# Kernel optimization log

Hardware: AMD Instinct MI355X
Metric: run time of the kernel (lower is better)

## Reference

```python
"""Two layers of a chunk-causal hybrid streaming-encoder trunk with parallel head groups.

Each layer has two sub-layers.
1. Token-mixing sub-layer. The input goes through pre-RMSNorm and adaLN shift/scale from c, then ONE combined input projection. Its columns are partitioned among three head groups:
   A) RWKV-7 time mixing (4 heads x 64; data-dependent decay, vector-valued delta-rule state),
   B) differential attention (4 heads; two softmax maps per head with learned lambda, QK-norm, ALiBi, block-causal chunk mask),
   C) Conformer convolution module (GLU -> causal depthwise conv width 31 -> LayerNorm -> swish, 256 channels).
   The group outputs are concatenated (256 + 512 + 256 = D_MODEL) and passed through ONE output projection, then added to the residual with an adaLN gate.
2. Channel-mixing sub-layer: pre-RMSNorm, adaLN modulation, squared-ReLU MLP (4 * D_MODEL hidden), gated residual.

Inputs:  x (BATCH, SEQ, D_MODEL), c (BATCH, D_MODEL), per-layer parameters stacked on a leading DEPTH axis.
Output:  (BATCH, SEQ, D_MODEL).
"""
import math
import jax, jax.numpy as jnp
from jax import lax

D_MODEL = 1024
BATCH = 16
SEQ = 2048
DEPTH = 2

CHUNK = 64
Q_BLOCK = 128

D_MIX = D_MODEL
A_HEADS = 4
A_HEAD_DIM = 64
A_WIDTH = A_HEADS * A_HEAD_DIM
DECAY_LORA = 64
ICLR_LORA = 64
GATE_LORA = 128
A_COLS = 3 * A_WIDTH + DECAY_LORA + ICLR_LORA + GATE_LORA
B_HEADS = 4
B_QK_DIM = 64
B_V_DIM = 2 * B_QK_DIM
B_WIDTH = B_HEADS * B_V_DIM
B_QK_COLS = B_HEADS * 2 * B_QK_DIM
B_COLS = 2 * B_QK_COLS + B_WIDTH
C_WIDTH = D_MIX - A_WIDTH - B_WIDTH
CONV_WIDTH = 31
C_COLS = 2 * C_WIDTH
N_IN = A_COLS + B_COLS + C_COLS
D_FF = 4 * D_MODEL
RMS_EPS = 1e-6
LN_EPS = 1e-5
LNX_EPS = 64e-5
NEG_INF = -1e30


def rms_norm(x, g, eps=RMS_EPS):
    xf = x.astype(jnp.float32)
    y = xf * lax.rsqrt(jnp.mean(xf * xf, axis=-1, keepdims=True) + eps)
    return (y * g.astype(jnp.float32)).astype(x.dtype)


def layer_norm(x, w, b, eps):
    xf = x.astype(jnp.float32)
    mu = jnp.mean(xf, axis=-1, keepdims=True)
    var = jnp.mean(jnp.square(xf - mu), axis=-1, keepdims=True)
    y = (xf - mu) * lax.rsqrt(var + eps)
    return (y * w.astype(jnp.float32) + b.astype(jnp.float32)).astype(x.dtype)


def alibi_slopes(n_heads):
    return jnp.asarray([2.0 ** (-8.0 * (h + 1) / n_heads) for h in range(n_heads)], dtype=jnp.float32)


def rwkv7_mix(p_a, mu, w0, w2, a0, a2, g2, k_k, k_a, r_k, lnx_w, lnx_b):
    '''RWKV-7 time mixing on group-A columns p_a (B, T, A_COLS) -> (B, T, A_WIDTH).'''
    bsz, t_len, _ = p_a.shape
    prev = jnp.pad(p_a[:, :-1], ((0, 0), (1, 0), (0, 0)))
    p_a = p_a + mu * (prev - p_a)
    r, k, v, dw, da, dg = jnp.split(
        p_a, [A_WIDTH, 2 * A_WIDTH, 3 * A_WIDTH, 3 * A_WIDTH + DECAY_LORA,
              3 * A_WIDTH + DECAY_LORA + ICLR_LORA], axis=-1)
    w = -jax.nn.softplus(-(w0 + jnp.tanh(dw) @ w2)) - 0.5
    decay = jnp.exp(-jnp.exp(w.astype(jnp.float32)))
    a = jax.nn.sigmoid(a0 + da @ a2)
    g = jax.nn.sigmoid(dg) @ g2
    hs = (bsz, t_len, A_HEADS, A_HEAD_DIM)
    kk = (k * k_k).astype(jnp.float32).reshape(hs)
    kk = kk / jnp.maximum(jnp.linalg.norm(kk, axis=-1, keepdims=True), 1e-12)
    k = k * (1.0 + (a - 1.0) * k_a)
    rh = r.astype(jnp.float32).reshape(hs)
    kh = k.astype(jnp.float32).reshape(hs)
    vh = v.astype(jnp.float32).reshape(hs)
    ah = a.astype(jnp.float32).reshape(hs)
    wh = decay.reshape(hs)

    def step(state, inp):
        r_t, w_t, k_t, v_t, kk_t, a_t = inp
        sa = jnp.einsum('bhij,bhj->bhi', state, -kk_t)
        state = (state * w_t[:, :, None, :]
                 + sa[..., None] * (kk_t * a_t)[:, :, None, :]
                 + v_t[..., None] * k_t[:, :, None, :])
        y_t = jnp.einsum('bhij,bhj->bhi', state, r_t)
        return state, y_t

    xs = tuple(jnp.moveaxis(arr, 1, 0) for arr in (rh, wh, kh, vh, kk, ah))
    s0 = jnp.zeros((bsz, A_HEADS, A_HEAD_DIM, A_HEAD_DIM), jnp.float32)
    _, ys = lax.scan(step, s0, xs)
    y = jnp.moveaxis(ys, 0, 1)
    y = layer_norm(y, lnx_w.reshape(A_HEADS, A_HEAD_DIM), lnx_b.reshape(A_HEADS, A_HEAD_DIM), LNX_EPS)
    bonus = jnp.sum(rh * kh * r_k.astype(jnp.float32), axis=-1, keepdims=True) * vh
    out = (y + bonus).reshape(bsz, t_len, A_WIDTH).astype(p_a.dtype) * g
    return out


def diff_attention(p_b, q_norm_g, k_norm_g, lq1, lk1, lq2, lk2, subln_g, lambda_init):
    '''Differential attention on group-B columns p_b (B, T, B_COLS) -> (B, T, B_WIDTH).'''
    bsz, t_len, _ = p_b.shape
    q, k, v = jnp.split(p_b, [B_QK_COLS, 2 * B_QK_COLS], axis=-1)
    q = q.reshape(bsz, t_len, B_HEADS, 2, B_QK_DIM)
    k = k.reshape(bsz, t_len, B_HEADS, 2, B_QK_DIM)
    v = v.reshape(bsz, t_len, B_HEADS, B_V_DIM).astype(jnp.float32)
    q = rms_norm(q, q_norm_g) * (B_QK_DIM ** -0.5)
    k = rms_norm(k, k_norm_g)
    lam = (jnp.exp(jnp.sum(lq1.astype(jnp.float32) * lk1.astype(jnp.float32)))
           - jnp.exp(jnp.sum(lq2.astype(jnp.float32) * lk2.astype(jnp.float32))) + lambda_init)
    slopes = alibi_slopes(B_HEADS)[:, None, None, None]
    outs = []
    for blk in range(t_len // Q_BLOCK):
        q0 = blk * Q_BLOCK
        k_end = q0 + Q_BLOCK
        tq = jnp.arange(q0, k_end)
        tk = jnp.arange(k_end)
        s = jnp.einsum('bqhcd,bkhcd->bhcqk', q[:, q0:k_end], k[:, :k_end]).astype(jnp.float32)
        dist = jnp.abs(tq[:, None] - tk[None, :]).astype(jnp.float32)
        s = s - slopes * dist
        allowed = (tk[None, :] // CHUNK) <= (tq[:, None] // CHUNK)
        s = jnp.where(allowed, s, NEG_INF)
        p = jax.nn.softmax(s, axis=-1)
        attn = p[:, :, 0] - lam * p[:, :, 1]
        outs.append(jnp.einsum('bhqk,bkhe->bqhe', attn, v[:, :k_end]))
    o = jnp.concatenate(outs, axis=1)
    o = rms_norm(o, subln_g) * (1.0 - lambda_init)
    return o.reshape(bsz, t_len, B_WIDTH).astype(p_b.dtype)


def conformer_conv(p_c, conv_w, conv_b, ln_w, ln_b):
    '''Conformer conv module on group-C columns p_c (B, T, C_COLS) -> (B, T, C_WIDTH).'''
    a, b = jnp.split(p_c, 2, axis=-1)
    h = a * jax.nn.sigmoid(b)
    h = lax.conv_general_dilated(
        h, conv_w[:, None, :], window_strides=(1,), padding=[(CONV_WIDTH - 1, 0)],
        dimension_numbers=('NWC', 'WIO', 'NWC'), feature_group_count=C_WIDTH) + conv_b
    h = layer_norm(h, ln_w, ln_b, LN_EPS)
    return jax.nn.silu(h)


def setup_inputs(seed: int = 0) -> dict:
    key = jax.random.key(seed)
    ks = iter(jax.random.split(key, 40))

    def nrm(shape, scale):
        return jax.random.normal(next(ks), shape, jnp.float32) * scale

    def near_one(shape, noise=0.05):
        return 1.0 + nrm(shape, noise)

    L = DEPTH
    return {
        'x': nrm((BATCH, SEQ, D_MODEL), 1.0),
        'c': nrm((BATCH, D_MODEL), 1.0),
        'ada_w': nrm((L, D_MODEL, 6 * D_MODEL), 0.5 * D_MODEL ** -0.5),
        'ada_b': nrm((L, 6 * D_MODEL), 0.01),
        'norm1_g': near_one((L, D_MODEL)),
        'w_in': nrm((L, D_MODEL, N_IN), D_MODEL ** -0.5),
        'tshift_mu': jax.random.uniform(next(ks), (L, A_COLS), jnp.float32),
        'decay_w0': jax.random.uniform(next(ks), (L, A_WIDTH), jnp.float32, minval=-6.0, maxval=-1.0),
        'decay_w2': nrm((L, DECAY_LORA, A_WIDTH), 0.1 * DECAY_LORA ** -0.5),
        'iclr_a0': nrm((L, A_WIDTH), 0.1),
        'iclr_a2': nrm((L, ICLR_LORA, A_WIDTH), 0.5 * ICLR_LORA ** -0.5),
        'gate_g2': nrm((L, GATE_LORA, A_WIDTH), GATE_LORA ** -0.5),
        'k_k': 0.85 + nrm((L, A_WIDTH), 0.05),
        'k_a': near_one((L, A_WIDTH)),
        'r_k': nrm((L, A_HEADS, A_HEAD_DIM), 0.1),
        'lnx_w': near_one((L, A_WIDTH)),
        'lnx_b': nrm((L, A_WIDTH), 0.01),
        'q_norm_g': near_one((L, B_QK_DIM)),
        'k_norm_g': near_one((L, B_QK_DIM)),
        'lambda_q1': nrm((L, B_QK_DIM), 0.1),
        'lambda_k1': nrm((L, B_QK_DIM), 0.1),
        'lambda_q2': nrm((L, B_QK_DIM), 0.1),
        'lambda_k2': nrm((L, B_QK_DIM), 0.1),
        'subln_g': near_one((L, B_V_DIM)),
        'conv_w': nrm((L, CONV_WIDTH, C_WIDTH), CONV_WIDTH ** -0.5),
        'conv_b': nrm((L, C_WIDTH), 0.01),
        'conv_ln_w': near_one((L, C_WIDTH)),
        'conv_ln_b': nrm((L, C_WIDTH), 0.01),
        'w_out': nrm((L, D_MIX, D_MODEL), D_MIX ** -0.5),
        'norm2_g': near_one((L, D_MODEL)),
        'mlp_w1': nrm((L, D_MODEL, D_FF), D_MODEL ** -0.5),
        'mlp_w2': nrm((L, D_FF, D_MODEL), D_FF ** -0.5),
    }


def reference(x, c, ada_w, ada_b, norm1_g, w_in, tshift_mu, decay_w0, decay_w2, iclr_a0,
              iclr_a2, gate_g2, k_k, k_a, r_k, lnx_w, lnx_b, q_norm_g, k_norm_g,
              lambda_q1, lambda_k1, lambda_q2, lambda_k2, subln_g, conv_w, conv_b,
              conv_ln_w, conv_ln_b, w_out, norm2_g, mlp_w1, mlp_w2):
    cond = jax.nn.silu(c)
    for i in range(DEPTH):
        mod = cond @ ada_w[i] + ada_b[i]
        sh1, sc1, g1, sh2, sc2, g2 = [m[:, None, :] for m in jnp.split(mod, 6, axis=-1)]
        lambda_init = 0.8 - 0.6 * math.exp(-0.3 * i)

        h = rms_norm(x, norm1_g[i]) * (1.0 + sc1) + sh1
        proj = h @ w_in[i]
        p_a, p_b, p_c = jnp.split(proj, [A_COLS, A_COLS + B_COLS], axis=-1)
        y_a = rwkv7_mix(p_a, tshift_mu[i], decay_w0[i], decay_w2[i], iclr_a0[i], iclr_a2[i],
                        gate_g2[i], k_k[i], k_a[i], r_k[i], lnx_w[i], lnx_b[i])
        y_b = diff_attention(p_b, q_norm_g[i], k_norm_g[i], lambda_q1[i], lambda_k1[i],
                             lambda_q2[i], lambda_k2[i], subln_g[i], lambda_init)
        y_c = conformer_conv(p_c, conv_w[i], conv_b[i], conv_ln_w[i], conv_ln_b[i])
        y = jnp.concatenate([y_a, y_b, y_c], axis=-1) @ w_out[i]
        x = x + g1 * y

        h = rms_norm(x, norm2_g[i]) * (1.0 + sc2) + sh2
        f = jnp.square(jax.nn.relu(h @ mlp_w1[i])) @ mlp_w2[i]
        x = x + g2 * f
    return x
```

## Files before the change

kernel.hip:

```cpp
#include <hip/hip_runtime.h>
#include <hip/hip_cooperative_groups.h>
#include <hip/hip_fp16.h>
#include <cstdio>
#include <cstdint>
namespace cg = cooperative_groups;
namespace pg8 {
#define PG8_LAS __attribute__((address_space(3)))
typedef unsigned short bf16_t;
typedef short bf16x8 __attribute__((ext_vector_type(8)));
typedef float f32x4 __attribute__((ext_vector_type(4)));
typedef unsigned u32x4 __attribute__((ext_vector_type(4)));
constexpr int BM = 256, BK = 64, HALF = 128, HTB = HALF * BK * 2  , STAGE_BYTES = 8 * HTB, NXCD = 8, WGM = 8;

__host__ __device__ __forceinline__ int lds_byte(int r, int c) { const int st = (r >> 4) * 2 + (c >> 5), rr = r & 15, cc = c & 31, ob = rr * 64 + cc * 2; return st * 1024 + (ob ^ (((ob >> 9) & 1) << 5)); }
__host__ __device__ __forceinline__ void stage_rc(int b, int& R, int& C) { const int st = b / 1024, sb = b % 1024, swz = sb ^ (((sb >> 9) & 1) << 5); R = (st >> 1) * 16 + swz / 64; C = (st & 1) * 32 + (swz % 64) / 2; }
__host__ __device__ __forceinline__ int perm32(int rho) { const int n = rho >> 4, i = rho & 15; return 8 * (i >> 2) + 4 * n + (i & 3); }

struct Unit { int pm, pn; };
struct Gemm { const bf16_t* A; const bf16_t* Bt; int M, N, K; };

struct StaticOrder {
    int nM, nN, nwg, G, c;
    __host__ __device__ void init(int M, int N, int G_, int c_) { nM = M / BM; nN = N / BM; nwg = nM * nN; G = G_; c = c_; }
    __host__ __device__ bool next(int i, Unit& u) const {
// ... 659 lines not shown
#pragma unroll
    for (int nt = 0; nt < 8; ++nt) { O[0][nt] = mfma16(vf0[nt], A0, O[0][nt]); O[1][nt] = mfma16(vf0[nt], B0, O[1][nt]); }
#pragma unroll
    for (int nt = 0; nt < 8; ++nt) { O[0][nt] = mfma16(vf1[nt], A1, O[0][nt]); O[1][nt] = mfma16(vf1[nt], B1, O[1][nt]); }
}
__device__ __forceinline__ void attn_unit(const Args& a, int l, float lam, float one_m_li, float bsh, int b, int h, int p, unsigned char* lds, int tid, int wave, int lane) {
    asm volatile("" : "+v"(tid), "+v"(lane));
    const bf16* P = (const bf16*)(a.ws + WS_P); const bf16* VT = (const bf16*)(a.ws + WS_VT); bf16* Y = (bf16*)(a.ws + WS_Y);
    bf16* L0 = (bf16*)lds;
    const int r = lane & 15, g = lane >> 4;
    const int qc = 2 * p + (wave >> 2), nt_all = 2 * p + 2;
    const int tq = 128 * p + 16 * wave + r; const size_t rowb = (size_t)b * T; const size_t vtb = ((size_t)b * 4 + h) * 128 * T;
    const float slope2 = exp2f(-2.f * (float)(h + 1)) * 1.4426950408889634f;
    bf16x8* qb = (bf16x8*)(lds + 2 * AT_BUF * 2) + wave * 256 + lane;
#pragma unroll
    for (int c = 0; c < 2; ++c)
#pragma unroll
        for (int ks = 0; ks < 2; ++ks) qb[(c * 2 + ks) * 64] = *(const bf16x8*)(P + (rowb + tq) * NIN + 1024 + (h * 2 + c) * 64 + ks * 32 + g * 8);
    float lsum[2] = {0.f, 0.f};
    f32x4 O[2][8];
#pragma unroll
    for (int nt = 0; nt < 8; ++nt) { O[0][nt] = (f32x4){0.f, 0.f, 0.f, 0.f}; O[1][nt] = O[0][nt]; }
    u32x4 kr[2], vr[2];
    attn_issue(P, VT, rowb, vtb, h, tid, kr, vr);
    attn_store(L0, tid, kr, vr);
    attn_issue(P, VT, rowb + 64, vtb + 64, h, tid, kr, vr);
    __syncthreads();
    for (int kt = 0; kt < nt_all; ++kt) {
        if (kt + 1 < nt_all) { attn_store(L0 + ((kt + 1) & 1) * AT_BUF, tid, kr, vr);
            if (kt + 2 < nt_all) attn_issue(P, VT, rowb + (size_t)(kt + 2) * 64, vtb + (size_t)(kt + 2) * 64, h, tid, kr, vr); }
        if (kt <= qc) attn_tile(L0 + (kt & 1) * AT_BUF, kt, kt == qc, r, g, tq, slope2, bsh, qb, O, lsum);
        __syncthreads();
    }
    float l0 = lsum[0], l1 = lsum[1];
    l0 += shx(l0, 16); l0 += shx(l0, 32); l1 += shx(l1, 16); l1 += shx(l1, 32);
    const float i0 = 1.f / l0, i1 = lam / l1;
    float ss = 0.f;
#pragma unroll
    for (int nt = 0; nt < 8; ++nt)
#pragma unroll
        for (int j = 0; j < 4; ++j) { const float o = O[0][nt][j] * i0 - O[1][nt][j] * i1; O[0][nt][j] = o; ss += o * o; }
    ss += shx(ss, 16); ss += shx(ss, 32);
    const float sc = rsqrtf(ss * (1.f / 128.f) + 1e-6f) * one_m_li;
    const float* sg = inp(a, 23) + l * 128;
    bf16* yp = Y + (rowb + tq) * 1024 + 256 + h * 128;
#pragma unroll
    for (int nt = 0; nt < 8; ++nt) { const int v0 = nt * 16 + 4 * g; const f32x4 gg = *(const f32x4*)(sg + v0);
        u32x2 w; w.x = pk2(O[0][nt][0] * sc * gg[0], O[0][nt][1] * sc * gg[1]); w.y = pk2(O[0][nt][2] * sc * gg[2], O[0][nt][3] * sc * gg[3]);
        *(u32x2*)(yp + v0) = w; }
}
constexpr int SA_CH = 16, SA_NCH = T / SA_CH, SA_TICKS = 132;
constexpr int SA_SCB = 0, SA_KV = 2 * SA_CH * SC_REC * 4, SA_STAGE = 32768, SA_QB = SA_KV + 2 * SA_STAGE;
static_assert(SA_QB + 4 * 4096 <= LDS_CTL, "LDS map of the fused scan/attention phase");
#define SA_BAR() do { asm volatile("s_waitcnt vmcnt(0) lgkmcnt(0)" ::: "memory"); __builtin_amdgcn_s_barrier(); asm volatile("" ::: "memory"); } while (0)
#define SA_BAR_L() do { asm volatile("s_waitcnt lgkmcnt(0)" ::: "memory"); __builtin_amdgcn_s_barrier(); asm volatile("" ::: "memory"); } while (0)
__device__ __forceinline__ void role_bar(volatile LAS unsigned* cnt, unsigned& target, int lane, bool drain_vm) {
    if (drain_vm) asm volatile("s_waitcnt vmcnt(0) lgkmcnt(0)" ::: "memory"); else asm volatile("s_waitcnt lgkmcnt(0)" ::: "memory");
    target += 4u;
    if (lane == 0) __hip_atomic_fetch_add((LAS unsigned*)cnt, 1u, __ATOMIC_RELAXED, __HIP_MEMORY_SCOPE_WORKGROUP);
    unsigned spins = 0u;
    for (;;) { const unsigned v = (unsigned)__builtin_amdgcn_readfirstlane((int)*cnt); if (v >= target || ++spins > (1u << 18)) break; __builtin_amdgcn_s_sleep(1); }
    asm volatile("s_waitcnt lgkmcnt(0)" ::: "memory");
}
struct ScanPre { h16x8 a0, a1, v; f32x4 w; float sc; };
__device__ __forceinline__ void scanpre_issue(ScanPre& p, const h16* S16, const float* SW, const float* SCAL, size_t tok0, int h, int rg, int stid) {
    constexpr size_t ARR = (size_t)M * 256;
    const int ps = stid >> 7, sq = stid & 127, s = sq >> 3, q = sq & 7;
    const h16* bp = S16 + (size_t)(2 * ps) * ARR + (tok0 + s) * 256 + h * 64 + q * 8;
    p.a0 = *(const h16x8*)bp; p.a1 = *(const h16x8*)(bp + ARR);
    p.w = *(const f32x4*)(SW + (tok0 + (stid >> 4)) * 256 + h * 64 + (stid & 15) * 4);
    if (stid < 32) p.v = *(const h16x8*)(S16 + 4 * ARR + (tok0 + (stid >> 1)) * 256 + h * 64 + rg * 16 + (stid & 1) * 8);
    else if (stid < 64) p.sc = SCAL[((tok0 + ((stid - 32) >> 1)) * 4 + h) * 4 + (stid & 1)];
}
__device__ __forceinline__ void scanpre_store(const ScanPre& p, float* dst, int stid) {
    const int ps = stid >> 7, sq = stid & 127, s = sq >> 3, q = sq & 7;
    float* rec = dst + s * SC_REC + q * 8 + (ps ? 192 : 0);
    st8(rec, p.a0); st8(rec + 64, p.a1);
    *(f32x4*)(dst + (stid >> 4) * SC_REC + 128 + (stid & 15) * 4) = p.w;
    if (stid < 32) st8(dst + (stid >> 1) * SC_REC + 320 + (stid & 1) * 8, p.v);
    else if (stid < 64) dst[((stid - 32) >> 1) * SC_REC + 336 + (stid & 1)] = p.sc;
}
__device__ __forceinline__ void attn_dma(const bf16* P, const bf16* VT, size_t rowk, size_t vtk, int h, int aw, int lane, LAS unsigned char* stage) {
    const int q = (lane & 7) ^ ((lane >> 3) & 7);
    const char* ub; unsigned voff, kstride;
    if (aw < 2) { ub = (const char*)(P + rowk * NIN + 1536 + (h * 2 + aw) * 64); voff = (unsigned)(((lane >> 3) * NIN + q * 8) * 2); kstride = 8u * NIN * 2u; }
    else { ub = (const char*)(VT + vtk + (size_t)(aw - 2) * 64 * T); voff = (unsigned)(((lane >> 3) * T + q * 8) * 2); kstride = 8u * T * 2u; }
#pragma unroll
    for (int k = 0; k < 8; ++k)
        __builtin_amdgcn_global_load_lds((const unsigned*)(ub + (size_t)k * kstride + voff), (LAS unsigned*)(stage + aw * 8192 + k * 1024), 16, 0, 0);
}
__device__ __forceinline__ void attn_tile_sw(const unsigned char* Lb, int kt, bool diag, int r, int g, int tq, float slope2, float bsh, const bf16x8* qb, f32x4 (&O)[2][8], float (&lsum)[2]) {
    const int r7 = r & 7;
    bf16x8 kf0[4][2], kf1[4][2];
#pragma unroll
    for (int k4 = 0; k4 < 4; ++k4)
#pragma unroll
        for (int ks = 0; ks < 2; ++ks) { const int off = ((k4 * 16 + r) * 8 + ((ks * 4 + g) ^ r7)) * 16; kf0[k4][ks] = *(const bf16x8*)(Lb + off); kf1[k4][ks] = *(const bf16x8*)(Lb + 8192 + off); }
    bf16x8 qf[2][2];
#pragma unroll
    for (int c = 0; c < 2; ++c)
#pragma unroll
        for (int ks = 0; ks < 2; ++ks) if (c * 2 + ks < 3) qf[c][ks] = qb[(c * 2 + ks) * 64];
    f32x4 init[4];
    if (diag) {
#pragma unroll
        for (int k4 = 0; k4 < 4; ++k4)
#pragma unroll
            for (int j = 0; j < 4; ++j) init[k4][j] = -slope2 * fabsf((float)(tq - (kt * 64 + k4 * 16 + 4 * g + j))) - bsh;
    } else {
        const float base = slope2 * (float)(kt * 64 + 4 * g - tq) - bsh;
#pragma unroll
        for (int k4 = 0; k4 < 4; ++k4)
#pragma unroll
            for (int j = 0; j < 4; ++j) init[k4][j] = fmaf(slope2, (float)(k4 * 16 + j), base);
    }
    __builtin_amdgcn_sched_barrier(0);
    f32x4 s0[4], s1[4];
#pragma unroll
    for (int k4 = 0; k4 < 4; ++k4) { s0[k4] = mfma16(kf0[k4][0], qf[0][0], init[k4]); s1[k4] = mfma16(kf1[k4][0], qf[1][0], init[k4]); s0[k4] = mfma16(kf0[k4][1], qf[0][1], s0[k4]); }
    __builtin_amdgcn_sched_barrier(0);
    bf16x8 vf0[8], vf1[8];
#pragma unroll
    for (int nt = 0; nt < 8; ++nt) vf0[nt] = *(const bf16x8*)(Lb + 16384 + (nt * 16 + r) * 128 + ((g ^ r7) * 16));
    __builtin_amdgcn_sched_barrier(0);
    qf[1][1] = qb[3 * 64];
    float p0 = 0.f, p1 = 0.f;
    unsigned pa[8], pbk[8];
#pragma unroll
    for (int k4 = 0; k4 < 4; ++k4) {
        s1[k4] = mfma16(kf1[k4][1], qf[1][1], s1[k4]);
#pragma unroll
        for (int j = 0; j < 4; ++j) { s0[k4][j] = __builtin_amdgcn_exp2f(s0[k4][j]); p0 += s0[k4][j]; }
        pa[2 * k4] = pg8::cvt_pk_bf16(s0[k4][0], s0[k4][1]); pa[2 * k4 + 1] = pg8::cvt_pk_bf16(s0[k4][2], s0[k4][3]);
        __builtin_amdgcn_sched_barrier(0);
    }
    const bf16x8 A0 = __builtin_bit_cast(bf16x8, (u32x4){pa[0], pa[1], pa[2], pa[3]}), A1 = __builtin_bit_cast(bf16x8, (u32x4){pa[4], pa[5], pa[6], pa[7]});
#pragma unroll
    for (int nt = 0; nt < 8; ++nt) vf1[nt] = *(const bf16x8*)(Lb + 16384 + (nt * 16 + r) * 128 + (((4 + g) ^ r7) * 16));
    __builtin_amdgcn_sched_barrier(0);
#pragma unroll
    for (int k4 = 0; k4 < 4; ++k4) {
#pragma unroll
        for (int q = 0; q < 4; ++q) { const int nt = (4 * k4 + q) & 7; if (k4 < 2) O[0][nt] = mfma16(vf0[nt], A0, O[0][nt]); else O[0][nt] = mfma16(vf1[nt], A1, O[0][nt]); }
#pragma unroll
        for (int j = 0; j < 4; ++j) { s1[k4][j] = __builtin_amdgcn_exp2f(s1[k4][j]); p1 += s1[k4][j]; }
        pbk[2 * k4] = pg8::cvt_pk_bf16(s1[k4][0], s1[k4][1]); pbk[2 * k4 + 1] = pg8::cvt_pk_bf16(s1[k4][2], s1[k4][3]);
        __builtin_amdgcn_sched_barrier(0);
    }
    lsum[0] += p0; lsum[1] += p1;
    const bf16x8 B0 = __builtin_bit_cast(bf16x8, (u32x4){pbk[0], pbk[1], pbk[2], pbk[3]}), B1 = __builtin_bit_cast(bf16x8, (u32x4){pbk[4], pbk[5], pbk[6], pbk[7]});
#pragma unroll
    for (int nt = 0; nt < 8; ++nt) { O[1][nt] = mfma16(vf0[nt], B0, O[1][nt]); O[1][nt] = mfma16(vf1[nt], B1, O[1][nt]); }
}
__device__ __forceinline__ void phase_scan_attn(const Args& a, int l, unsigned char* lds, int tid, int wave, int lane) {
    for (int w0 = blockIdx.x; w0 < 256; w0 += gridDim.x) {
        asm volatile("" : "+v"(tid), "+v"(lane));
        const int w = (gridDim.x == 256) ? ((w0 & 7) * 32 + (w0 >> 3)) : w0;
        const int bh = w >> 2, sub = w & 3, b = bh >> 2, h = bh & 3;
        const size_t tokb = (size_t)b * T;
        volatile LAS unsigned* rcnt = (volatile LAS unsigned*)((LAS unsigned char*)lds + LDS_CTL - 64);
        if (tid < 8) rcnt[tid] = 0u;
        __syncthreads();
        unsigned rtarget = 0u;
        if (wave < 4) {
            const h16* S16 = (const h16*)(a.ws + WS_S16); const float* SW = (const float*)(a.ws + WS_SW); const float* SCAL = (const float*)(a.ws + WS_SCAL); float* YR = (float*)(a.ws + WS_YR);
            float* scb = (float*)(lds + SA_SCB);
            const int rg = sub, rowl = wave * 4 + (lane >> 4), jq = lane & 15;
            ScanPre pre; pre.a0 = (h16x8)(h16)0.f; pre.a1 = pre.a0; pre.v = pre.a0; pre.w = (f32x4){0.f, 0.f, 0.f, 0.f}; pre.sc = 0.f;
            scanpre_issue(pre, S16, SW, SCAL, tokb, h, rg, tid); scanpre_store(pre, scb, tid);
            role_bar(rcnt, rtarget, lane, false);
            f32x4 S = {0.f, 0.f, 0.f, 0.f}; float yk = 0.f;
            float* yout = YR + (tokb + jq) * 256 + h * 64 + rg * 16 + rowl;
#pragma unroll 1
            for (int i = 0; i < SA_TICKS; ++i) {
                if (i < SA_NCH) {
                    if (i + 1 < SA_NCH) scanpre_issue(pre, S16, SW, SCAL, tokb + (size_t)(i + 1) * SA_CH, h, rg, tid);
                    const float* src = scb + (i & 1) * SA_CH * SC_REC;
                    ScanOps A, B;
                    scan_ld(A, src, jq, rowl);
#pragma unroll
                    for (int s_ = 0; s_ < SA_CH; s_ += 2) {
                        scan_ld(B, src + (s_ + 1) * SC_REC, jq, rowl);
                        scan_step(S, yk, A, jq, s_);
                        if (s_ + 2 < SA_CH) scan_ld(A, src + (s_ + 2) * SC_REC, jq, rowl);
                        scan_step(S, yk, B, jq, s_ + 1);
                    }
                    yout[(size_t)(i * SA_CH) * 256] = yk;
                    if (i + 1 < SA_NCH) scanpre_store(pre, scb + ((i + 1) & 1) * SA_CH * SC_REC, tid);
                }
                role_bar(rcnt, rtarget, lane, false);
            }
        } else {
            const bf16* P = (const bf16*)(a.ws + WS_P); const bf16* VT = (const bf16*)(a.ws + WS_VT); bf16* Y = (bf16*)(a.ws + WS_Y);
            float s1 = 0.f, s2 = 0.f, mq = 0.f, mk = 0.f;
            for (int i = 0; i < 64; ++i) { s1 += inp(a, 19)[l * 64 + i] * inp(a, 20)[l * 64 + i]; s2 += inp(a, 21)[l * 64 + i] * inp(a, 22)[l * 64 + i];
                mq = fmaxf(mq, fabsf(inp(a, 17)[l * 64 + i])); mk = fmaxf(mk, fabsf(inp(a, 18)[l * 64 + i])); }
            const float li = __builtin_bit_cast(float, __builtin_amdgcn_readfirstlane(l == 0 ? 0x3e4ccccd : 0x3eb60549));
            const float lam = __builtin_bit_cast(float, __builtin_amdgcn_readfirstlane(__builtin_bit_cast(int, expf(s1) - expf(s2) + li))), one_m_li = 1.f - li;
            const float bsh = __builtin_bit_cast(float, __builtin_amdgcn_readfirstlane(__builtin_bit_cast(int, 8.f * mq * mk * 1.4426950408889634f)));
            const int aw = wave - 4, r = lane & 15, g = lane >> 4;
            const size_t vtb = ((size_t)b * 4 + h) * 128 * T;
            const float slope2 = exp2f(-2.f * (float)(h + 1)) * 1.4426950408889634f;
            LAS unsigned char* kv = (LAS unsigned char*)lds + SA_KV;
            bf16x8* qb = (bf16x8*)(lds + SA_QB) + aw * 256 + lane;
            const float* sg = inp(a, 23) + l * 128;
            attn_dma(P, VT, tokb, vtb, h, aw, lane, kv);
            role_bar(rcnt + 4, rtarget, lane, true);
            int ti = 0;
#pragma unroll 1
            for (int u = 0; u < 8; ++u) {
                const int pq = sub * 4 + (u >> 1), qc = (u & 1) ? 31 - pq : pq;
                const int pqn = sub * 4 + ((u + 1) >> 1);
                const int tq = qc * 64 + aw * 16 + r;
#pragma unroll
                for (int c = 0; c < 2; ++c)
#pragma unroll
                    for (int ks = 0; ks < 2; ++ks) qb[(c * 2 + ks) * 64] = *(const bf16x8*)(P + (tokb + tq) * NIN + 1024 + (h * 2 + c) * 64 + ks * 32 + g * 8);
                float lsum[2] = {0.f, 0.f};
                f32x4 O[2][8];
#pragma unroll
                for (int nt = 0; nt < 8; ++nt) { O[0][nt] = (f32x4){0.f, 0.f, 0.f, 0.f}; O[1][nt] = O[0][nt]; }
#pragma unroll 1
                for (int kt = 0; kt <= qc; ++kt) {
                    const int ktn = kt < qc ? kt + 1 : 0;
                    if (kt < qc || u < 7) attn_dma(P, VT, tokb + (size_t)ktn * 64, vtb + (size_t)ktn * 64, h, aw, lane, kv + ((ti + 1) & 1) * SA_STAGE);
                    attn_tile_sw((const unsigned char*)lds + SA_KV + (ti & 1) * SA_STAGE, kt, kt == qc, r, g, tq, slope2, bsh, qb, O, lsum);
                    if (kt == qc) {
                        float l0 = lsum[0], l1 = lsum[1];
                        l0 += shx(l0, 16); l0 += shx(l0, 32); l1 += shx(l1, 16); l1 += shx(l1, 32);
                        const float i0 = 1.f / l0, i1 = lam / l1;
                        float ss = 0.f;
#pragma unroll
                        for (int nt = 0; nt < 8; ++nt)
#pragma unroll
                            for (int j = 0; j < 4; ++j) { const float o = O[0][nt][j] * i0 - O[1][nt][j] * i1; O[0][nt][j] = o; ss += o * o; }
                        ss += shx(ss, 16); ss += shx(ss, 32);
                        const float sc = rsqrtf(ss * (1.f / 128.f) + 1e-6f) * one_m_li;
                        bf16* yp = Y + (tokb + tq) * 1024 + 256 + h * 128;
#pragma unroll
                        for (int nt = 0; nt < 8; ++nt) { const int v0 = nt * 16 + 4 * g; const f32x4 gg = *(const f32x4*)(sg + v0);
                            u32x2 wv; wv.x = pk2(O[0][nt][0] * sc * gg[0], O[0][nt][1] * sc * gg[1]); wv.y = pk2(O[0][nt][2] * sc * gg[2], O[0][nt][3] * sc * gg[3]);
                            *(u32x2*)(yp + v0) = wv; }
                    }
                    role_bar(rcnt + 4, rtarget, lane, true); ++ti;
                }
                (void)pqn;
            }
        }
        __syncthreads();
    }
}
__device__ __forceinline__ void conv_unit(const Args& a, int l, int b, int t0, unsigned char* lds, int tid, int wave, int lane) {
    const bf16* P = (const bf16*)(a.ws + WS_P); bf16* Y = (bf16*)(a.ws + WS_Y);
    constexpr int HP = 264, OP = 260;
    bf16* hb = (bf16*)lds;
    float* ob = (float*)(lds + 94 * HP * 2);
    asm volatile("" : "+v"(tid), "+v"(lane));
    const size_t rowb = (size_t)b * T;
    for (int ch = tid; ch < 94 * 32; ch += 512) { const int rr = ch >> 5, cc = ch & 31; const int t = t0 - 30 + rr;
        u32x4 v = {0u, 0u, 0u, 0u};
        if (t >= 0) v = *(const u32x4*)(P + (rowb + t) * NIN + 2560 + cc * 8);
        *(u32x4*)(hb + rr * HP + cc * 8) = v; }
    __syncthreads();
    const int cp = tid & 127, tg = tid >> 7;
    const float* cw = inp(a, 24) + (size_t)l * 31 * 256 + 2 * cp;
    const f32x2 cb = *(const f32x2*)(inp(a, 25) + l * 256 + 2 * cp);
    float acc0[16], acc1[16];
#pragma unroll
    for (int i = 0; i < 16; ++i) { acc0[i] = cb[0]; acc1[i] = cb[1]; }
    f32x2 wv[31];
#pragma unroll
    for (int w = 0; w < 31; ++w) wv[w] = *(const f32x2*)(cw + w * 256);
#pragma unroll
    for (int rho = 0; rho < 46; ++rho) { const unsigned hv = *(const unsigned*)(hb + (tg * 16 + rho) * HP + 2 * cp); const float h0 = bflo(hv), h1 = bfhi(hv);
#pragma unroll
        for (int i = 0; i < 16; ++i) { const int w = rho - i; if (w >= 0 && w < 31) { acc0[i] += h0 * wv[w][0]; acc1[i] += h1 * wv[w][1]; } } }
#pragma unroll
    for (int i = 0; i < 16; ++i) *(f32x2*)(ob + (tg * 16 + i) * OP + 2 * cp) = (f32x2){acc0[i], acc1[i]};
    __syncthreads();
    const f32x4 lw = *(const f32x4*)(inp(a, 26) + l * 256 + 4 * lane), lb = *(const f32x4*)(inp(a, 27) + l * 256 + 4 * lane);
    for (int i = 0; i < 8; ++i) { const int tok = wave * 8 + i;
        const f32x4 x = *(const f32x4*)(ob + tok * OP + 4 * lane);
        const float mu = wave_sum((x[0] + x[1]) + (x[2] + x[3])) * (1.f / 256.f);
        const f32x4 d = x - mu;
        const float var = wave_sum((d[0] * d[0] + d[1] * d[1]) + (d[2] * d[2] + d[3] * d[3])) * (1.f / 256.f);
        const f32x4 y = d * rsqrtf(var + 1e-5f) * lw + lb;
        u32x2 w; w.x = pk2(y[0] * sigmoidf_(y[0]), y[1] * sigmoidf_(y[1])); w.y = pk2(y[2] * sigmoidf_(y[2]), y[3] * sigmoidf_(y[3]));
        *(u32x2*)(Y + (rowb + t0 + tok) * 1024 + 768 + 4 * lane) = w; }
    __syncthreads();
}
__device__ __forceinline__ void phase_mix(const Args& a, int l, unsigned char* lds, int tid, int wave, int lane) {
    for (int u = blockIdx.x; u < 512; u += gridDim.x) conv_unit(a, l, u >> 5, (u & 31) * 64, lds, tid, wave, lane);
    const float* YR = (const float*)(a.ws + WS_YR); const h16* SV = (const h16*)(a.ws + WS_S16) + 4 * (size_t)M * 256; const bf16* G = (const bf16*)(a.ws + WS_G);
    const float* SCAL = (const float*)(a.ws + WS_SCAL); bf16* Y = (bf16*)(a.ws + WS_Y);
    const f32x4 lw = *(const f32x4*)(inp(a, 15) + l * 256 + 4 * lane), lb = *(const f32x4*)(inp(a, 16) + l * 256 + 4 * lane);
    const int gw = blockIdx.x * 8 + wave, NGW = gridDim.x * 8, tpw = ((M + NGW - 1) / NGW + 3) & ~3;
    const int tend = (gw + 1) * tpw < M ? (gw + 1) * tpw : M;
    for (int t0_ = gw * tpw; t0_ < tend; t0_ += 4) {
        f32x4 y[4]; h16x4 v[4]; u32x2 gv[4]; float bn[4];
#pragma unroll
        for (int i = 0; i < 4; ++i) { const size_t tok = (size_t)(t0_ + i);
            y[i] = *(const f32x4*)(YR + tok * 256 + 4 * lane); v[i] = *(const h16x4*)(SV + tok * 256 + 4 * lane); gv[i] = *(const u32x2*)(G + tok * 256 + 4 * lane);
            bn[i] = SCAL[(tok * 4 + (lane >> 4)) * 4 + 2]; }
#pragma unroll
        for (int i = 0; i < 4; ++i) {
            const float mu = rowsum16((y[i][0] + y[i][1]) + (y[i][2] + y[i][3])) * (1.f / 64.f);
            const f32x4 d = y[i] - mu;
            const float var = rowsum16((d[0] * d[0] + d[1] * d[1]) + (d[2] * d[2] + d[3] * d[3])) * (1.f / 64.f);
            const f32x4 yn = d * rsqrtf(var + 64e-5f) * lw + lb;
            u32x2 w; w.x = pk2((yn[0] + bn[i] * (float)v[i][0]) * bflo(gv[i].x), (yn[1] + bn[i] * (float)v[i][1]) * bfhi(gv[i].x));
            w.y = pk2((yn[2] + bn[i] * (float)v[i][2]) * bflo(gv[i].y), (yn[3] + bn[i] * (float)v[i][3]) * bfhi(gv[i].y));
            *(u32x2*)(Y + (size_t)(t0_ + i) * 1024 + 4 * lane) = w; }
    }
}

#define XB_TMO      128
#define XB_XCNT(j)  (256  + 64 * (j))
#define XB_XSUB(j)  (1280 + 64 * (j))
#define XB_XGEN(j)  (2304 + 64 * (j))
#define XB_TOP      3328
#define XB_TOPGEN   3392
#define XCD_BAR_WORDS 3456
#define XB_SPIN_CAP (1u << 18)

__device__ __forceinline__ unsigned xb_ld(unsigned* p)              { return __hip_atomic_load(p, __ATOMIC_RELAXED, __HIP_MEMORY_SCOPE_AGENT); }
__device__ __forceinline__ unsigned xb_add(unsigned* p, unsigned v) { return __hip_atomic_fetch_add(p, v, __ATOMIC_RELAXED, __HIP_MEMORY_SCOPE_AGENT); }
__device__ __forceinline__ unsigned xb_xcc_id() { return (unsigned)__builtin_amdgcn_s_getreg((3 << 11) | 20) & 0xFu; }
#define XB_SPIN(cond, bar) do { unsigned _sp = 0; while (cond) { __builtin_amdgcn_s_sleep(1); \
    if ((++_sp & 255u) == 0u) { if (xb_ld(&(bar)[XB_TMO])) break; if (_sp > XB_SPIN_CAP) { atomicAdd(&(bar)[XB_TMO], 1u); break; } } } } while (0)

struct XcdBarrier {
    unsigned* bar; unsigned x;
    volatile LAS unsigned* st;
};

__device__ __forceinline__ XcdBarrier xcd_barrier_post(unsigned* bar, volatile LAS unsigned* st) {
    XcdBarrier b; b.bar = bar; b.x = xb_xcc_id(); b.st = st;
    if (threadIdx.x == 0) (void)xb_add(&bar[XB_XCNT(b.x)], 1u);
    return b;
}
__device__ __forceinline__ void xcd_barrier_complete(unsigned* bar, unsigned x, unsigned& nloc, unsigned& nx) {
    const unsigned G = gridDim.x * gridDim.y * gridDim.z;
    unsigned sum, cnt, mine, sp = 0u;
    for (;;) {
        sum = 0u; cnt = 0u; mine = 0u;
#pragma unroll
        for (unsigned j = 0; j < 16; ++j) { const unsigned c = xb_ld(&bar[XB_XCNT(j)]); sum += c; cnt += (c > 0u) ? 1u : 0u; mine = (j == x) ? c : mine; }
        if (sum == G) break;
        __builtin_amdgcn_s_sleep(1);
        if ((++sp & 255u) == 0u) { if (xb_ld(&bar[XB_TMO])) break; if (sp > XB_SPIN_CAP) { atomicAdd(&bar[XB_TMO], 1u); break; } }
    }
    nloc = mine > 0u ? mine : 1u; nx = cnt > 0u ? cnt : 1u;
}

__device__ __forceinline__ void xcd_barrier(const XcdBarrier& b) {
    asm volatile("s_waitcnt vmcnt(0)" ::: "memory");
    __syncthreads();
    if (threadIdx.x == 0) {
        unsigned* bar = b.bar;
        __builtin_amdgcn_s_waitcnt(0);
        unsigned nloc = b.st[0], nx = b.st[1];
        if (nloc == 0u) { xcd_barrier_complete(bar, b.x, nloc, nx); b.st[0] = nloc; b.st[1] = nx; }
        const unsigned old = xb_add(&bar[XB_XSUB(b.x)], 1u);
        const unsigned gen = old / nloc;
        if (old + 1u == (gen + 1u) * nloc) {
            __builtin_amdgcn_fence(__ATOMIC_RELEASE, "agent");
            asm volatile("s_waitcnt vmcnt(0)" ::: "memory");
            const unsigned og = xb_add(&bar[XB_TOP], 1u);
            const unsigned tg = og / nx;
            if (og + 1u == (tg + 1u) * nx) xb_add(&bar[XB_TOPGEN], 1u);
            else XB_SPIN(xb_ld(&bar[XB_TOPGEN]) == tg, bar);
            __builtin_amdgcn_fence(__ATOMIC_ACQUIRE, "agent");
            xb_add(&bar[XB_XGEN(b.x)], 1u);
            asm volatile("s_waitcnt vmcnt(0)" ::: "memory");
        } else {
            XB_SPIN(xb_ld(&bar[XB_XGEN(b.x)]) == gen, bar);
            __builtin_amdgcn_fence(__ATOMIC_ACQUIRE, "agent");
            asm volatile("s_waitcnt vmcnt(0)" ::: "memory");
        }
    }
    __syncthreads();
}

__global__ void __launch_bounds__(512, 2) mk_fwd(Args a) {
    extern __shared__ __attribute__((aligned(16))) unsigned char lds[];
    cg::grid_group grid = cg::this_grid();
    const int wave_s = __builtin_amdgcn_readfirstlane((int)threadIdx.x >> 6);
#define TIDS int lane_ = __builtin_amdgcn_mbcnt_hi(~0u, __builtin_amdgcn_mbcnt_lo(~0u, 0u)); asm volatile("" : "+v"(lane_)); const int lane = lane_, wave = wave_s; int tid = wave * 64 + lane; (void)lane; (void)wave; (void)tid
    unsigned* barw = (unsigned*)(a.ws + WS_BAR);
    if (a.ph_lo == 0 && blockIdx.x == 0) for (int i = threadIdx.x; i < XCD_BAR_WORDS; i += 512) barw[i] = 0u;
    if (threadIdx.x < 2) ((volatile LAS unsigned*)(lds + LDS_CTL))[threadIdx.x] = 0u;
    __syncthreads();
    XcdBarrier xbar; xbar.bar = barw; xbar.x = 0; xbar.st = (volatile LAS unsigned*)(lds + LDS_CTL);
    bool posted = false;
    if (a.ph_lo == 0 && a.ph_hi > 1) { grid.sync(); xbar = xcd_barrier_post(barw, (volatile LAS unsigned*)(lds + LDS_CTL)); posted = true; }
#pragma unroll 1
    for (int ph = a.ph_lo; ph < a.ph_hi; ++ph) {
        if (ph == 0) { { TIDS; phase_weights(a, lds, wave, lane); } __syncthreads(); { TIDS; phase_ada(a, lds, tid, wave, lane); } }
        else {
            const int l = (ph - 1) / 9, k = (ph - 1) % 9;
            const float* modl = (const float*)(a.ws + WS_MOD) + (size_t)l * 16 * 6144;
            if (k == 6 || (k == 0 && l == 1)) continue;
            if (k == 1 || k == 5 || k == 7 || k == 8) {
                const unsigned char* wb = a.ws + WS_WB + (size_t)l * WB_LAYER;
                pg8::Gemm g; pg8::EpiDyn E; E.O = nullptr; E.ldc = 0; E.base = nullptr; E.out = nullptr; E.gate = nullptr;
                E.ssq_in = nullptr; E.bias = nullptr; E.bstride = 0; E.rtab = nullptr; E.XS = nullptr; E.ssq_out = nullptr; E.gn = nullptr; E.scv = nullptr;
                const float* BIAS = (const float*)(a.ws + WS_BIAS);
                if (k == 1) { g.A = (const bf16*)(a.ws + WS_XN); g.Bt = (const bf16*)(wb + WB_IN); g.N = NIN; g.K = D; E.kind = 0; E.O = (bf16*)(a.ws + WS_P); E.ldc = NIN;
                    if (l == 1) { E.ssq_in = (const float*)(a.ws + WS_SSQA); E.bias = BIAS; E.bstride = NIN; } }
                else if (k == 5) { g.A = (const bf16*)(a.ws + WS_Y); g.Bt = (const bf16*)(wb + WB_OUT); g.N = D; g.K = D; E.kind = 2; E.base = l == 0 ? inp(a, 0) : a.out; E.out = a.out; E.gate = modl + 2048;
                    E.XS = (bf16*)(a.ws + WS_XN); E.ssq_out = (float*)(a.ws + WS_SSQB); E.gn = inp(a, 29) + l * 1024; E.scv = modl + 4096; }
                else if (k == 7) { g.A = (const bf16*)(a.ws + WS_XN); g.Bt = (const bf16*)(wb + WB_W1); g.N = FF; g.K = D; E.kind = 1; E.O = (bf16*)(a.ws + WS_H); E.ldc = FF;
                    E.ssq_in = (const float*)(a.ws + WS_SSQB); E.bias = BIAS + 16 * NIN + (size_t)l * 16 * FF; E.bstride = FF; }
                else { g.A = (const bf16*)(a.ws + WS_H); g.Bt = (const bf16*)(wb + WB_W2); g.N = D; g.K = FF; E.kind = 2; E.base = a.out; E.out = a.out; E.gate = modl + 5120;
                    if (l == 0) { E.XS = (bf16*)(a.ws + WS_XN); E.ssq_out = (float*)(a.ws + WS_SSQA); E.gn = inp(a, 4) + 1024; E.scv = (const float*)(a.ws + WS_MOD) + (size_t)16 * 6144 + 1024; } }
                g.M = M;
                pg8::StaticOrder S; S.init(M, g.N, gridDim.x, blockIdx.x);
                E.rtab = (const LAS float*)((LAS unsigned char*)lds + 131072);
                if (E.ssq_in) { TIDS;
                    LAS float* rt = (LAS float*)((LAS unsigned char*)lds + 131072);
                    for (int idx = tid; idx < 8 * 256; idx += 512) { pg8::Unit u_; if (!S.next(idx >> 8, u_)) break;
                        const f32x4* sp = (const f32x4*)(E.ssq_in + (size_t)(u_.pm * 256 + (idx & 255)) * 16); const f32x4 t = (sp[0] + sp[1]) + (sp[2] + sp[3]);
                        rt[idx] = rsqrtf(((t[0] + t[1]) + (t[2] + t[3])) * (1.f / 1024.f) + 1e-6f); }
                    __syncthreads(); }
                { TIDS; pg8::gemm_phase<pg8::EpiDyn, pg8::StaticOrder, true, true>((LAS unsigned char*)lds, g, S, E, tid); }
            }
            else if (k == 0) { TIDS; phase_xn(inp(a, 0), inp(a, 4), modl, 0, 1024, (bf16*)(a.ws + WS_XN), wave, lane); phase_bias(a, wave, lane); }
            else if (k == 2) { TIDS; phase_premix(a, l, lds, tid, wave, lane); }
            else if (k == 3) { TIDS; phase_scan_attn(a, l, lds, tid, wave, lane); }
            else { TIDS; phase_mix(a, l, lds, tid, wave, lane); }
        }
        if (ph + 1 < a.ph_hi) {
            if (!posted) { grid.sync(); xbar = xcd_barrier_post(barw, (volatile LAS unsigned*)(lds + LDS_CTL)); posted = true; }
            else xcd_barrier(xbar);
        }
    }
}

#ifndef MK_MULTI
#define MK_MULTI 0
#endif
extern "C" void kernel_launch(void* const* d_in, const int* in_sizes, int n_in, void* d_out, int out_size, void* d_ws, size_t ws_size, hipStream_t stream) {
    static int grid = 0;
    if (grid == 0) {
        if (n_in != 32 || out_size != M * D || ws_size < WS_END) { fprintf(stderr, "kernel_launch: unexpected shapes (n_in %d out %d ws %zu)\n", n_in, out_size, ws_size); grid = -1; return; }
        int dev = 0, cus = 0, per_cu = 0;
        (void)hipGetDevice(&dev); (void)hipDeviceGetAttribute(&cus, hipDeviceAttributeMultiprocessorCount, dev);
        (void)hipFuncSetAttribute((const void*)mk_fwd, hipFuncAttributeMaxDynamicSharedMemorySize, LDS_BYTES);
        (void)hipOccupancyMaxActiveBlocksPerMultiprocessor(&per_cu, (const void*)mk_fwd, 512, LDS_BYTES);
        if (per_cu < 1) { fprintf(stderr, "kernel_launch: occupancy query says %d blocks per CU\n", per_cu); per_cu = 1; }
        grid = cus * per_cu;
        (void)hipGetLastError();
    }
    if (grid < 0) return;
    Args a{};
    for (int i = 0; i < 32; ++i) a.in[i] = (const float*)d_in[i];
    a.out = (float*)d_out; a.ws = (unsigned char*)d_ws;
#if MK_MULTI
    for (int p = 0; p < 19; ++p) { a.ph_lo = p; a.ph_hi = p + 1; hipLaunchKernelGGL(mk_fwd, dim3(grid), dim3(512), LDS_BYTES, stream, a); }
#else
    a.ph_lo = 0; a.ph_hi = 19;
    void* args[] = {&a};
    hipError_t e = hipLaunchCooperativeKernel((const void*)mk_fwd, dim3(grid), dim3(512), args, LDS_BYTES, stream);
    if (e != hipSuccess) fprintf(stderr, "cooperative launch failed: %s (grid %d)\n", hipGetErrorString(e), grid);
#endif
}
```

Baseline: 2.904 ms.

## Move conformer conv into idle waves of scan/attention phase, batch rsqrt table loads

```diff
diff --git a/kernel.hip b/kernel.hip
--- a/kernel.hip
+++ b/kernel.hip
@@ -835,6 +835,46 @@
 #pragma unroll
     for (int nt = 0; nt < 8; ++nt) { O[1][nt] = mfma16(vf0[nt], B0, O[1][nt]); O[1][nt] = mfma16(vf1[nt], B1, O[1][nt]); }
 }
+__device__ __forceinline__ void conv_role(const Args& a, int l, int b, int t0, unsigned char* base, int atid, int aw, int lane, volatile LAS unsigned* cnt, unsigned& target) {
+    const bf16* P = (const bf16*)(a.ws + WS_P); bf16* Y = (bf16*)(a.ws + WS_Y);
+    constexpr int HP = 264, OP = 260;
+    bf16* hb = (bf16*)base;
+    float* ob = (float*)(base + 62 * HP * 2);
+    const size_t rowb = (size_t)b * T;
+    { u32x4 hv_[8];
+#pragma unroll
+        for (int i = 0; i < 8; ++i) { const int ch = atid + 256 * i, rr = ch >> 5, cc = ch & 31, t = t0 - 30 + rr; hv_[i] = (u32x4){0u, 0u, 0u, 0u};
+            if (ch < 62 * 32 && t >= 0) hv_[i] = *(const u32x4*)(P + (rowb + t) * NIN + 2560 + cc * 8); }
+#pragma unroll
+        for (int i = 0; i < 8; ++i) { const int ch = atid + 256 * i, rr = ch >> 5, cc = ch & 31; if (ch < 62 * 32) *(u32x4*)(hb + rr * HP + cc * 8) = hv_[i]; } }
+    role_bar(cnt, target, lane, true);
+    const int cp = atid & 127, tg = atid >> 7;
+    const float* cw = inp(a, 24) + (size_t)l * 31 * 256 + 2 * cp;
+    const f32x2 cb = *(const f32x2*)(inp(a, 25) + l * 256 + 2 * cp);
+    float acc0[16], acc1[16];
+#pragma unroll
+    for (int i = 0; i < 16; ++i) { acc0[i] = cb[0]; acc1[i] = cb[1]; }
+    f32x2 wv[31];
+#pragma unroll
+    for (int w = 0; w < 31; ++w) wv[w] = *(const f32x2*)(cw + w * 256);
+#pragma unroll
+    for (int rho = 0; rho < 46; ++rho) { const unsigned hv = *(const unsigned*)(hb + (tg * 16 + rho) * HP + 2 * cp); const float h0 = bflo(hv), h1 = bfhi(hv);
+#pragma unroll
+        for (int i = 0; i < 16; ++i) { const int w = rho - i; if (w >= 0 && w < 31) { acc0[i] += h0 * wv[w][0]; acc1[i] += h1 * wv[w][1]; } } }
+#pragma unroll
+    for (int i = 0; i < 16; ++i) *(f32x2*)(ob + (tg * 16 + i) * OP + 2 * cp) = (f32x2){acc0[i], acc1[i]};
+    role_bar(cnt, target, lane, true);
+    const f32x4 lw = *(const f32x4*)(inp(a, 26) + l * 256 + 4 * lane), lb = *(const f32x4*)(inp(a, 27) + l * 256 + 4 * lane);
+    for (int i = 0; i < 8; ++i) { const int tok = aw * 8 + i;
+        const f32x4 x = *(const f32x4*)(ob + tok * OP + 4 * lane);
+        const float mu = wave_sum((x[0] + x[1]) + (x[2] + x[3])) * (1.f / 256.f);
+        const f32x4 d = x - mu;
+        const float var = wave_sum((d[0] * d[0] + d[1] * d[1]) + (d[2] * d[2] + d[3] * d[3])) * (1.f / 256.f);
+        const f32x4 y = d * rsqrtf(var + 1e-5f) * lw + lb;
+        u32x2 w; w.x = pk2(y[0] * sigmoidf_(y[0]), y[1] * sigmoidf_(y[1])); w.y = pk2(y[2] * sigmoidf_(y[2]), y[3] * sigmoidf_(y[3]));
+        *(u32x2*)(Y + (rowb + t0 + tok) * 1024 + 768 + 4 * lane) = w; }
+    role_bar(cnt, target, lane, true);
+}
 __device__ __forceinline__ void phase_scan_attn(const Args& a, int l, unsigned char* lds, int tid, int wave, int lane) {
     for (int w0 = blockIdx.x; w0 < 256; w0 += gridDim.x) {
         asm volatile("" : "+v"(tid), "+v"(lane));
@@ -929,6 +969,7 @@
                 }
                 (void)pqn;
             }
+            for (int q = 0; q < 4; ++q) { const int cu = w * 4 + q; conv_role(a, l, cu >> 6, (cu & 63) * 32, lds + SA_KV, aw * 64 + lane, aw, lane, rcnt + 4, rtarget); }
         }
         __syncthreads();
     }
@@ -973,7 +1014,6 @@
     __syncthreads();
 }
 __device__ __forceinline__ void phase_mix(const Args& a, int l, unsigned char* lds, int tid, int wave, int lane) {
-    for (int u = blockIdx.x; u < 512; u += gridDim.x) conv_unit(a, l, u >> 5, (u & 31) * 64, lds, tid, wave, lane);
     const float* YR = (const float*)(a.ws + WS_YR); const h16* SV = (const h16*)(a.ws + WS_S16) + 4 * (size_t)M * 256; const bf16* G = (const bf16*)(a.ws + WS_G);
     const float* SCAL = (const float*)(a.ws + WS_SCAL); bf16* Y = (bf16*)(a.ws + WS_Y);
     const f32x4 lw = *(const f32x4*)(inp(a, 15) + l * 256 + 4 * lane), lb = *(const f32x4*)(inp(a, 16) + l * 256 + 4 * lane);
@@ -1102,9 +1142,15 @@
                 E.rtab = (const LAS float*)((LAS unsigned char*)lds + 131072);
                 if (E.ssq_in) { TIDS;
                     LAS float* rt = (LAS float*)((LAS unsigned char*)lds + 131072);
-                    for (int idx = tid; idx < 8 * 256; idx += 512) { pg8::Unit u_; if (!S.next(idx >> 8, u_)) break;
-                        const f32x4* sp = (const f32x4*)(E.ssq_in + (size_t)(u_.pm * 256 + (idx & 255)) * 16); const f32x4 t = (sp[0] + sp[1]) + (sp[2] + sp[3]);
-                        rt[idx] = rsqrtf(((t[0] + t[1]) + (t[2] + t[3])) * (1.f / 1024.f) + 1e-6f); }
+                    f32x4 sq_[4][4]; bool ok_[4];
+#pragma unroll
+                    for (int i = 0; i < 4; ++i) { const int idx = tid + 512 * i; pg8::Unit u_; ok_[i] = S.next(idx >> 8, u_);
+                        const f32x4* sp = (const f32x4*)(E.ssq_in + (size_t)((ok_[i] ? u_.pm : 0) * 256 + (idx & 255)) * 16);
+#pragma unroll
+                        for (int q = 0; q < 4; ++q) sq_[i][q] = sp[q]; }
+#pragma unroll
+                    for (int i = 0; i < 4; ++i) { const f32x4 t = (sq_[i][0] + sq_[i][1]) + (sq_[i][2] + sq_[i][3]);
+                        if (ok_[i]) rt[tid + 512 * i] = rsqrtf(((t[0] + t[1]) + (t[2] + t[3])) * (1.f / 1024.f) + 1e-6f); }
                     __syncthreads(); }
                 { TIDS; pg8::gemm_phase<pg8::EpiDyn, pg8::StaticOrder, true, true>((LAS unsigned char*)lds, g, S, E, tid); }
             }
```

After: 2.855 ms. About the same (-1.7%).
